# Performance work log

Hardware: AMD Instinct MI355X
Metric: run time of the kernel (lower is better)

Reference implementation:

```python
import math
import jax
import jax.numpy as jnp
from jax import lax

D_MODEL = 2048
BATCH = 8
SEQ = 2048
DEPTH = 2

GRID_W = 64
CTX_LEN = 256
EPS = 1e-6
N_SUB = 3
N_MOD = 3 * N_SUB
D_FF = 5632
MIX_WIDTH = D_MODEL
S5_WIDTH = D_MODEL // 2
S5_GROUP = 16
S5_GROUPS = S5_WIDTH // S5_GROUP
S5_STATE = 64
NA_HEADS = 8
NA_HEAD_DIM = 128
NA_WIDTH = NA_HEADS * NA_HEAD_DIM
NA_KH_MAX = 8
NA_KW = 16
EVEN_IN = S5_WIDTH + 3 * NA_WIDTH
HY_WIDTH = D_MODEL // 2
HY_ORDER = 2
HY_SHORT = 3
HY_BANDS = 16
HY_EMB = 1 + 2 * HY_BANDS
HY_HIDDEN = 64
HY_N_MID = 2
HY_DECAY_TARGET = 1e-2
HY_FAST_PCT = 0.3
HY_SLOW_PCT = 1.5
HY_FILTER_STD = 0.007
SSD_INNER = D_MODEL // 2
SSD_HEAD_DIM = 64
SSD_HEADS = SSD_INNER // SSD_HEAD_DIM
SSD_GROUPS = 4
SSD_STATE = 128
SSD_CONV = 3
SSD_CHUNK = 128
SSD_BC = SSD_GROUPS * SSD_STATE
SSD_XBC = SSD_INNER + 2 * SSD_BC
ODD_IN = 3 * HY_WIDTH + SSD_INNER + SSD_XBC + 2 * SSD_HEADS
F32 = jnp.float32


def _rmsnorm(x, g):
    xf = x.astype(F32)
    y = xf * lax.rsqrt(jnp.mean(xf * xf, axis=-1, keepdims=True) + EPS)
    return (y * g.astype(F32)).astype(x.dtype)


def _pre(h, g, m, i):
    return _rmsnorm(h, g) * (1 + m[:, 3 * i + 1]) + m[:, 3 * i]


def _swiglu(h, wg, wu, wd):
    return (jax.nn.silu(h @ wg) * (h @ wu)) @ wd


def _dwconv(u, w, b):
    k = w.shape[0]
    y = lax.conv_general_dilated(u, w[:, None, :].astype(u.dtype), (1,), [(k // 2, k // 2)],
                                 dimension_numbers=('NWC', 'WIO', 'NWC'),
                                 feature_group_count=u.shape[-1])
    return y + b.astype(u.dtype)


def _lin_combine(left, right):
    a_l, b_l = left
    a_r, b_r = right
    return a_l * a_r, a_r * b_l + b_r


def _s5_discretize(a_re, a_im, log_dt, b_re, b_im):
    lam = lax.complex(a_re.astype(F32), a_im.astype(F32))
    dt = jnp.exp(log_dt.astype(F32))[:, None]
    a_bar = jnp.exp(lam * dt)
    b_bar = ((a_bar - 1.0) / lam)[..., None] * lax.complex(b_re.astype(F32), b_im.astype(F32))
    return a_bar, b_bar


def _s5_scan(u, a_bar, b_bar, s0, reverse):
    if reverse:
        u = jnp.flip(u, 1)
    bu = jnp.einsum('gph,blgh->blgp', b_bar, u.astype(jnp.complex64))
    if s0 is not None:
        bu = bu.at[:, 0].add(a_bar * s0)
    a = jnp.broadcast_to(a_bar, (1,) + bu.shape[1:])
    _, s = lax.associative_scan(_lin_combine, (a, bu), axis=1)
    final = s[:, -1]
    if reverse:
        s = jnp.flip(s, 1)
    return s, final


def _s5_readout(c_mat, s):
    return jnp.einsum('ghp,blgp->blgh', c_mat, s).real


def _s5_mixer(uc, ul, a_re, a_im, log_dt, b_re, b_im, c_re, c_im, d, glu_w, glu_b, ctx_out):
    def grp(u):
        return u.astype(F32).reshape(u.shape[0], u.shape[1], S5_GROUPS, S5_GROUP)
    uc, ul = grp(uc), grp(ul)
    d = d.astype(F32)
    yl = d * ul
    yc = d * uc if ctx_out else None
    for k, rev in ((0, False), (1, True)):
        a_bar, b_bar = _s5_discretize(a_re[k], a_im[k], log_dt[k], b_re[k], b_im[k])
        c_mat = lax.complex(c_re[k].astype(F32), c_im[k].astype(F32))
        sc, fin = _s5_scan(uc, a_bar, b_bar, None, rev)
        sl, _ = _s5_scan(ul, a_bar, b_bar, fin, rev)
        yl = yl + _s5_readout(c_mat, sl)
        if ctx_out:
            yc = yc + _s5_readout(c_mat, sc)

    def glu(y):
        y = jax.nn.gelu(y.reshape(y.shape[0], y.shape[1], S5_WIDTH))
        return y * jax.nn.sigmoid(y @ glu_w.astype(F32) + glu_b.astype(F32))
    return (glu(yc) if ctx_out else None), glu(yl)


def _split_qkv(p):
    qkv = p[..., S5_WIDTH:].reshape(p.shape[0], p.shape[1], 3, NA_HEADS, NA_HEAD_DIM)
    return qkv[:, :, 0], qkv[:, :, 1], qkv[:, :, 2]


def _na_latent(q, k, v, kc, vc, rpb):
    bsz, length, heads, hd = q.shape
    rows = length // GRID_W
    kh = min(NA_KH_MAX, rows)
    scale = hd ** -0.5
    qg = q.reshape(bsz, rows, GRID_W, heads, hd)
    kg = k.reshape(bsz, rows, GRID_W, heads, hd)
    vg = v.reshape(bsz, rows, GRID_W, heads, hd)
    col = jnp.arange(GRID_W)
    cs = jnp.clip(col - NA_KW // 2, 0, GRID_W - NA_KW)
    col_mask = (col[None, :] >= cs[:, None]) & (col[None, :] < cs[:, None] + NA_KW)
    dc_idx = jnp.clip(col[None, :] - col[:, None] + NA_KW - 1, 0, 2 * NA_KW - 2)
    rpb_c = rpb.astype(F32)[:, :, dc_idx]
    n_loc = kh * GRID_W

    def row_block(r):
        rs = jnp.clip(r - kh // 2, 0, rows - kh)
        qr = lax.dynamic_index_in_dim(qg, r, axis=1, keepdims=False)
        kr = lax.dynamic_slice_in_dim(kg, rs, kh, axis=1)
        vr = lax.dynamic_slice_in_dim(vg, rs, kh, axis=1)
        dr_idx = rs + jnp.arange(kh) - r + NA_KH_MAX - 1
        bias = jnp.transpose(rpb_c[:, dr_idx], (0, 2, 1, 3))
        s_loc = jnp.einsum('bqhd,bjkhd->bhqjk', qr, kr).astype(F32) * scale + bias[None]
        s_loc = jnp.where(col_mask[None, None, :, None, :], s_loc, -jnp.inf)
        s_ctx = jnp.einsum('bqhd,bchd->bhqc', qr, kc).astype(F32) * scale
        p = jax.nn.softmax(jnp.concatenate([s_loc.reshape(bsz, heads, GRID_W, n_loc), s_ctx], -1), axis=-1)
        p_loc = p[..., :n_loc].reshape(bsz, heads, GRID_W, kh, GRID_W).astype(v.dtype)
        p_ctx = p[..., n_loc:].astype(v.dtype)
        return (jnp.einsum('bhqjk,bjkhd->bqhd', p_loc, vr)
                + jnp.einsum('bhqc,bchd->bqhd', p_ctx, vc))

    out = lax.map(row_block, jnp.arange(rows))
    return jnp.transpose(out, (1, 0, 2, 3, 4)).reshape(bsz, length, heads * hd)


def _attend_dense(q, k, v):
    s = jnp.einsum('bqhd,bkhd->bhqk', q, k).astype(F32) * q.shape[-1] ** -0.5
    p = jax.nn.softmax(s, axis=-1).astype(v.dtype)
    return jnp.einsum('bhqk,bkhd->bqhd', p, v).reshape(q.shape[0], q.shape[1], -1)


def _even_mixer(hc, hl, w_in, w_out, s5_params, rpb, ctx_out):
    pc = hc @ w_in
    pl = hl @ w_in
    s5_c, s5_l = _s5_mixer(pc[..., :S5_WIDTH], pl[..., :S5_WIDTH], *s5_params, ctx_out)
    qc, kc, vc = _split_qkv(pc)
    ql, kl, vl = _split_qkv(pl)
    yl = jnp.concatenate([s5_l, _na_latent(ql, kl, vl, kc, vc, rpb)], axis=-1) @ w_out
    if not ctx_out:
        return None, yl
    yc = jnp.concatenate([s5_c, _attend_dense(qc, kc, vc)], axis=-1) @ w_out
    return yc, yl


def _hyena_filters(length, w_in, b_in, w_mid, b_mid, w_out, freq):
    t = jnp.linspace(0.0, 1.0, length, dtype=F32)[:, None]
    w = 2.0 * math.pi * jnp.arange(length, dtype=F32)[:, None] / length
    f = jnp.linspace(1e-4, HY_BANDS - 1, HY_BANDS, dtype=F32)[None, :]
    z = jnp.concatenate([t, jnp.cos(f * w), -jnp.sin(f * w)], axis=-1)
    freq = freq.astype(F32)
    h = jnp.sin(freq * (z @ w_in.astype(F32) + b_in.astype(F32)))
    for i in range(HY_N_MID):
        h = jnp.sin(freq * (h @ w_mid[i].astype(F32) + b_mid[i].astype(F32)))
    h = (h @ w_out.astype(F32)).reshape(length, HY_ORDER, 2, HY_WIDTH)
    max_decay = math.log(HY_DECAY_TARGET) / HY_FAST_PCT
    min_decay = math.log(HY_DECAY_TARGET) / HY_SLOW_PCT
    deltas = jnp.abs(jnp.linspace(min_decay, max_decay, HY_WIDTH, dtype=F32))
    decay = jnp.exp(-t * deltas[None, :])
    return h * decay[:, None, None, :]


def _bidir_fftconv(u, h_fwd, h_bwd, bias):
    length, ch = h_fwd.shape
    n = 2 * length
    k = jnp.concatenate([h_fwd, jnp.zeros((1, ch), F32), jnp.flip(h_bwd[1:], 0)], axis=0)
    uf = jnp.fft.rfft(u.astype(F32), n=n, axis=1)
    kf = jnp.fft.rfft(k, n=n, axis=0)
    y = jnp.fft.irfft(uf * kf[None], n=n, axis=1)[:, :length]
    return y + u.astype(F32) * bias.astype(F32)


def _hyena(p, short_w, short_b, w_in, b_in, w_mid, b_mid, w_out, freq, fbias):
    x1, x2, v = jnp.split(_dwconv(p, short_w, short_b).astype(F32), 3, axis=-1)
    h = _hyena_filters(p.shape[1], w_in, b_in, w_mid, b_mid, w_out, freq)
    z = x1 * _bidir_fftconv(v, h[:, 0, 0], h[:, 0, 1], fbias[0])
    return x2 * _bidir_fftconv(z, h[:, 1, 0], h[:, 1, 1], fbias[1])


def _ssd_chunked(x, dt, a, b, c, s0, with_output):
    bsz, length = x.shape[:2]
    q = min(SSD_CHUNK, length)
    nc = length // q
    e = SSD_HEADS // SSD_GROUPS
    xdt = (x * dt[..., None]).reshape(bsz, nc, q, SSD_GROUPS, e, SSD_HEAD_DIM)
    cum = jnp.cumsum((dt * a).reshape(bsz, nc, q, SSD_GROUPS, e), axis=2)
    bq = b.reshape(bsz, nc, q, SSD_GROUPS, SSD_STATE)
    xdt_w = xdt * jnp.exp(cum[:, :, -1:] - cum)[..., None]
    states = jnp.einsum('bcsgn,bcsgep->bcgepn', bq, xdt_w)
    chunk_decay = jnp.exp(cum[:, :, -1])
    if s0 is None:
        s0 = jnp.zeros((bsz, SSD_GROUPS, e, SSD_HEAD_DIM, SSD_STATE), F32)

    def step(s, inp):
        st, dec = inp
        return s * dec[..., None, None] + st, s
    s_final, s_prev = lax.scan(step, s0, (jnp.moveaxis(states, 1, 0), jnp.moveaxis(chunk_decay, 1, 0)))
    if not with_output:
        return None, s_final
    cq = c.reshape(bsz, nc, q, SSD_GROUPS, SSD_STATE)
    seg = cum[:, :, :, None] - cum[:, :, None, :]
    tri = jnp.tril(jnp.ones((q, q), bool))[None, None, :, :, None, None]
    lmat = jnp.exp(jnp.where(tri, seg, -jnp.inf))
    cb = jnp.einsum('bclgn,bcsgn->bclsg', cq, bq)
    y_diag = jnp.einsum('bclsge,bcsgep->bclgep', cb[..., None] * lmat, xdt)
# ... rest of the reference not shown
```

## Files before the change

kernel.hip:

```cpp
#include <hip/hip_runtime.h>
#include <cstdio>
#include <cstdint>
#define REP_CODE -1
namespace pg8 {
#define PG8_LAS __attribute__((address_space(3)))
typedef unsigned short bf16_t;
typedef short bf16x8 __attribute__((ext_vector_type(8)));
typedef float f32x4 __attribute__((ext_vector_type(4)));
typedef unsigned u32x4 __attribute__((ext_vector_type(4)));
constexpr int BM = 256, BK = 64, HALF = 128, HTB = HALF * BK * 2  , STAGE_BYTES = 8 * HTB, NXCD = 8, WGM = 8;

__host__ __device__ __forceinline__ int lds_byte(int r, int c) { const int st = (r >> 4) * 2 + (c >> 5), rr = r & 15, cc = c & 31, ob = rr * 64 + cc * 2; return st * 1024 + (ob ^ (((ob >> 9) & 1) << 5)); }
__host__ __device__ __forceinline__ void stage_rc(int b, int& R, int& C) { const int st = b / 1024, sb = b % 1024, swz = sb ^ (((sb >> 9) & 1) << 5); R = (st >> 1) * 16 + swz / 64; C = (st & 1) * 32 + (swz % 64) / 2; }
__host__ __device__ __forceinline__ int perm32(int rho) { const int n = rho >> 4, i = rho & 15; return 8 * (i >> 2) + 4 * n + (i & 3); }

struct Unit { int pm, pn, kq; };
struct Gemm { const bf16_t* A; const bf16_t* Bt; int M, N, K; int ld = 0; int kcb = 0; };


struct StaticOrder {
    int nM, nN, nwg, G, c;
    __host__ __device__ void init(int M, int N, int G_, int c_) { nM = M / BM; nN = N / BM; nwg = nM * nN; G = G_; c = c_; }
    __host__ __device__ bool next(int i, Unit& u) const {
        const long L = (long)i * G + c; if (L >= nwg) return false;
// ... 472 lines not shown
constexpr size_t WS_FILT = WS_MIX + (size_t)MT * DM * 2;
constexpr size_t WS_SCR = WS_FILT + (size_t)2 * 1024 * 4096 * 4;
constexpr size_t WS_G = WS_SCR, WS_VT = WS_G + (size_t)MT * 1024 * 2;
constexpr size_t WS_S5KF = WS_VT + (size_t)64 * 128 * (SEQ + CTXL) * 2;
constexpr size_t WS_S5W = WS_S5KF + (size_t)64 * 2 * 64 * 256 * 4;
constexpr size_t WS_S5V = WS_S5W + (size_t)64 * 256 * 1024 * 2;
constexpr size_t WS_S5SLOC = WS_S5V + (size_t)64 * 1024 * 256 * 2;
constexpr size_t WS_S5SIN = WS_S5SLOC + (size_t)64 * 288 * 256 * 4;
constexpr size_t WS_SCR0_END = WS_S5SIN + (size_t)64 * 288 * 256 * 2;
constexpr size_t SZ_CM = (size_t)1024 * ML * 2;
constexpr size_t WS_X1C = WS_SCR, WS_X2C = WS_X1C + SZ_CM, WS_VC = WS_X2C + SZ_CM, WS_ZC = WS_VC + SZ_CM, WS_XBC = WS_ZC + SZ_CM, WS_DT = WS_XBC + (size_t)MT * XBC_LD * 2, WS_SCR1_END = WS_DT + (size_t)MT * 32 * 4;
constexpr size_t WS_YS = WS_H;
constexpr size_t WS_PART = (WS_SCR0_END > WS_SCR1_END ? WS_SCR0_END : WS_SCR1_END);
constexpr size_t WS_H3 = WS_PART + (size_t)4 * MC * DM * 4;
constexpr size_t WS_XS16 = WS_H3 + (size_t)SEQ * 64 * 4;
constexpr size_t WS_END = WS_XS16 + (size_t)ML * DM * 2;
static_assert(WS_END <= (size_t)1152 * MiB, "workspace map exceeds the guaranteed d_ws size");
static_assert((size_t)2 * ML * 1024 * 2 <= (size_t)MT * DM * 2, "YS fits in H");
constexpr int CW_TMO = 0, CW_BAR = 4096, CW_XRANK = 8192, CW_CMAX = 16384, CW_CMAX_EV = CW_CMAX + 4 * 2 * DFF, CW_CMAX_OD = CW_CMAX_EV + EVEN_IN, CW_CMAX_END = CW_CMAX_OD + ODD_INP;
static_assert(CW_CMAX_END * 4 <= (int)CTL_ZERO_BYTES, "control words");
constexpr int RING_BYTES = 131072, SCR_BYTES = 139264, LDSCTL_OFF = SCR_BYTES, MISC_OFF = LDSCTL_OFF + 320, LDS_BYTES = 147456;

__device__ __forceinline__ float bf2f(unsigned v) { return __uint_as_float(v << 16); }
__device__ __forceinline__ unsigned f2bf(float f) { unsigned u = __float_as_uint(f); return (u + 0x7fffu + ((u >> 16) & 1u)) >> 16; }
__device__ __forceinline__ unsigned pk2(float lo, float hi) { return f2bf(lo) | (f2bf(hi) << 16); }
__device__ __forceinline__ float wave_sum(float v) {
#pragma unroll
    for (int o = 1; o < 64; o <<= 1) v += __shfl_xor(v, o);
    return v;
}
__device__ __forceinline__ float wave_max(float v) {
#pragma unroll
    for (int o = 1; o < 64; o <<= 1) v = fmaxf(v, __shfl_xor(v, o));
    return v;
}
__device__ __forceinline__ float silu_f(float x) { return x / (1.0f + __expf(-x)); }
__device__ __forceinline__ float rdlane(float v, int l) { return __int_as_float(__builtin_amdgcn_readlane(__float_as_int(v), l)); }

#ifndef I8_INPROJ
#define I8_INPROJ 1
#endif
#ifndef F8_DOWN
#define F8_DOWN 1
#endif
#define NSPLIT (F8_DOWN ? 2 : 4)
#ifndef EXP_A
#define EXP_A 0
#endif
#define I8_EV ((I8_INPROJ) & 1)
#define I8_OD (((I8_INPROJ) >> 1) & 1)
#ifndef SPLIT_CTX
#define SPLIT_CTX 1
#endif
#ifndef EMU_GU
#define EMU_GU 0
#endif
#ifndef EMU_D
#define EMU_D 0
#endif
__device__ __forceinline__ float q_e4m3(float x) {
    const float ax = fabsf(x);
    if (ax < 0.015625f) return rintf(x * 512.0f) * (1.0f / 512.0f);
    unsigned u = __float_as_uint(x); u += 0x7FFFFu + ((u >> 20) & 1u); u &= 0xFFF00000u; const float r = __uint_as_float(u);
    return fabsf(r) > 448.0f ? copysignf(448.0f, x) : r;
}
struct Args { const float* in[N_IN]; float* out; unsigned char* ws; int ph_lo, ph_hi; };
struct Frame {
    LAS unsigned char* lds; const float* const* in; float* out; unsigned char* ws;
    int tid, lane, wave, gw, ngw, G, xcd, xrank;
};

__device__ __forceinline__ void transpose_item(const float* W, int K, int N, bf16* WT, int k0, int n0, int drow0, LAS float* scr, int lane, float wscale = 0.f) {
#pragma unroll
    for (int i = 0; i < 32; ++i) { const int kk = 2 * i + (lane >> 5); float wv = __builtin_nontemporal_load(W + (size_t)(k0 + kk) * N + n0 + (lane & 31)); if (wscale > 0.f) wv = q_e4m3(wv * wscale) / wscale; else if (wscale < 0.f) { const float st = 5.5f * 0.02209708691f / 127.0f; wv = fminf(fmaxf(rintf(wv / st), -127.f), 127.f) * st; } scr[kk * 33 + (lane & 31)] = wv; }
    asm volatile("s_waitcnt lgkmcnt(0)" ::: "memory");
    const int c = lane & 7;
#pragma unroll
    for (int j = 0; j < 4; ++j) { const int n = (lane >> 3) + 8 * j; const LAS float* s = scr + (8 * c) * 33 + n;
        v4u o; o.x = pk2(s[0 * 33], s[1 * 33]); o.y = pk2(s[2 * 33], s[3 * 33]); o.z = pk2(s[4 * 33], s[5 * 33]); o.w = pk2(s[6 * 33], s[7 * 33]);
        *(v4u*)(WT + (size_t)(drow0 + n) * K + k0 + 8 * c) = o; }
    asm volatile("s_waitcnt lgkmcnt(0)" ::: "memory");
}
#ifndef REP_CODE
#define REP_CODE -1
#endif
#define P0REP(code) for (int _pr = 0; _pr < ((code) == REP_CODE ? 2 : 1); ++_pr)
__device__ __forceinline__ void transpose_f8_item(const float* W, int K, int N, unsigned char* WT, int k0, int n0, LAS float* scr, int lane, float wscale) {
#pragma unroll
    for (int i = 0; i < 32; ++i) { const int kk = 2 * i + (lane >> 5); scr[kk * 33 + (lane & 31)] = __builtin_nontemporal_load(W + (size_t)(k0 + kk) * N + n0 + (lane & 31)) * wscale; }
    asm volatile("s_waitcnt lgkmcnt(0)" ::: "memory");
    const int c = lane & 7;
#pragma unroll
    for (int j = 0; j < 4; ++j) { const int n = (lane >> 3) + 8 * j; const LAS float* sp = scr + (8 * c) * 33 + n;
        *(v2u*)(WT + (size_t)(n0 + n) * K + k0 + 8 * c) = (v2u){pg8::pack4_fp8(sp[0], sp[33], sp[66], sp[99]), pg8::pack4_fp8(sp[132], sp[165], sp[198], sp[231])}; }
    asm volatile("s_waitcnt lgkmcnt(0)" ::: "memory");
}
__device__ __forceinline__ void p0_prologue(Frame& F) {
    LAS float* scr = (LAS float*)(F.lds + F.wave * 16384);
    const float* const* in = F.in; unsigned char* ws = F.ws; const int lane = F.lane;
    constexpr int I_FFN1 = (DM / 64) * (DFF / 32);
    constexpr int I_FFN = 4 * I_FFN1;
    constexpr int I_EVIN = (DM / 64) * (EVEN_IN / 32), I_EVOUT = (DM / 64) * (DM / 32), I_GLU = (1024 / 64) * (1024 / 32), I_ODIN = (DM / 64) * (ODD_IN / 32), I_ODOUT = I_EVOUT;
    constexpr int NITEMS = I_FFN + I_EVOUT + I_GLU + I_ODOUT + I_EVIN + I_ODIN;
    P0REP(1001) for (int it = F.gw; it < NITEMS; it += F.ngw) {
        int r = it;
        if (r < I_FFN) { const int lab = r / I_FFN1, rr = r % I_FFN1; const int nblk = DM / 32, kb = rr / nblk, nb = rr % nblk;
            if (F8_DOWN) transpose_f8_item(in[I_WD] + (size_t)lab * DFF * DM, DFF, DM, ws + WS_WD + (size_t)lab * SZ_WD, kb * 64, nb * 32, scr, lane, 1024.f);
            else transpose_item(in[I_WD] + (size_t)lab * DFF * DM, DFF, DM, (bf16*)(ws + WS_WD + (size_t)lab * SZ_WD), kb * 64, nb * 32, nb * 32, scr, lane, EMU_D ? 1024.f : 0.f);
            continue; }
        r -= I_FFN;
        if (r < I_EVOUT) { const int nblk = DM / 32; transpose_item(in[I_EVWOUT], DM, DM, (bf16*)(ws + WS_WEVOUT), (r / nblk) * 64, (r % nblk) * 32, (r % nblk) * 32, scr, lane); continue; }
        r -= I_EVOUT;
        if (r < I_GLU) { const int nblk = 1024 / 32; transpose_item(in[I_GLUW], 1024, 1024, (bf16*)(ws + WS_WGLU), (r / nblk) * 64, (r % nblk) * 32, (r % nblk) * 32, scr, lane); continue; }
        r -= I_GLU;
        if (r < I_ODOUT) { const int nblk = DM / 32; transpose_item(in[I_ODWOUT], DM, DM, (bf16*)(ws + WS_WODOUT), (r / nblk) * 64, (r % nblk) * 32, (r % nblk) * 32, scr, lane); continue; }
        r -= I_ODOUT;
        if (r < I_EVIN) { if (I8_EV && !EXP_A) continue; const int nblk = EVEN_IN / 32; transpose_item(in[I_EVWIN], DM, EVEN_IN, (bf16*)(ws + WS_WEVIN), (r / nblk) * 64, (r % nblk) * 32, (r % nblk) * 32, scr, lane); continue; }
        r -= I_EVIN;
        if (!I8_OD) { const int nblk = ODD_IN / 32; transpose_item(in[I_ODWIN], DM, ODD_IN, (bf16*)(ws + WS_WODIN), (r / nblk) * 64, (r % nblk) * 32, (r % nblk) * 32, scr, lane); }
    }
    { v4u* z = (v4u*)(ws + WS_WODIN + (size_t)ODD_IN * DM * (I8_OD ? 1 : 2)); const int nz = (ODD_INP - ODD_IN) * DM * (I8_OD ? 1 : 2) / 16;
      for (int i = F.gw * 64 + lane; i < nz; i += F.ngw * 64) z[i] = (v4u){0u, 0u, 0u, 0u}; }
    { LAS float* sv = scr;
      P0REP(1003) for (int it = F.gw; it < 2 * 72 * 32; it += F.ngw) {
          const int kc = it & 31, cb = (it >> 5) % 72, l = it / (72 * 32);
          for (int idx = lane; idx < 9 * 64; idx += 64) { const int r = idx >> 6, kk = idx & 63; const float v = r < 8 ? in[I_C][r * DM + kc * 64 + kk] : in[I_CCTX][kc * 64 + kk]; sv[idx] = silu_f(v); }
          asm volatile("s_waitcnt lgkmcnt(0)" ::: "memory");
          f32x4 acc[9];
#pragma unroll
          for (int r = 0; r < 9; ++r) acc[r] = (f32x4){0.f, 0.f, 0.f, 0.f};
          const float* wp = in[I_MODW] + ((size_t)l * DM + kc * 64) * NMODC + cb * 256 + lane * 4;
#pragma unroll 16
          for (int kk = 0; kk < 64; ++kk) { const f32x4 w = __builtin_nontemporal_load((const f32x4*)(wp + (size_t)kk * NMODC));
#pragma unroll
              for (int r = 0; r < 9; ++r) acc[r] += w * sv[r * 64 + kk]; }
          float* op = (float*)(ws + WS_MODP) + ((size_t)(l * 32 + kc) * 9) * NMODC + cb * 256 + lane * 4;
#pragma unroll
          for (int r = 0; r < 9; ++r) *(f32x4*)(op + (size_t)r * NMODC) = acc[r];
          asm volatile("s_waitcnt lgkmcnt(0)" ::: "memory");
      } }
    { const float PI2 = 6.283185307179586f; float* H3 = (float*)(ws + WS_H3); LAS float* hl = scr; LAS float* zl = hl + 64;
      P0REP(1004) for (int pos = F.gw; pos < SEQ; pos += F.ngw) {
          const float w = PI2 * (float)pos / 2048.0f, tt = (float)pos / 2047.0f;
          if (lane < 32) { const int i = lane & 15; const float f = 1e-4f + (float)i * ((15.0f - 1e-4f) / 15.0f); const float a = f * w; zl[lane] = lane < 16 ? cosf(a) : -sinf(a); }
          asm volatile("s_waitcnt lgkmcnt(0)" ::: "memory");
          float pre = in[I_HYBIN][lane] + tt * in[I_HYWIN][lane];
#pragma unroll 4
          for (int e = 0; e < 32; e += 4) { const f32x4 z4 = *(const LAS f32x4*)(zl + e);
              pre += z4.x * in[I_HYWIN][(1 + e) * 64 + lane] + z4.y * in[I_HYWIN][(2 + e) * 64 + lane] + z4.z * in[I_HYWIN][(3 + e) * 64 + lane] + z4.w * in[I_HYWIN][(4 + e) * 64 + lane]; }
          const float fr = in[I_HYFREQ][lane]; float hv = sinf(fr * pre);
#pragma unroll
          for (int l2 = 0; l2 < 2; ++l2) { hl[lane] = hv; asm volatile("s_waitcnt lgkmcnt(0)" ::: "memory");
              float p0 = in[I_HYBMID][l2 * 64 + lane]; const float* wm = in[I_HYWMID] + l2 * 4096 + lane;
#pragma unroll 8
              for (int i = 0; i < 64; i += 4) { const f32x4 a0 = *(const LAS f32x4*)(hl + i); p0 += a0.x * wm[i * 64] + a0.y * wm[(i + 1) * 64] + a0.z * wm[(i + 2) * 64] + a0.w * wm[(i + 3) * 64]; }
              asm volatile("s_waitcnt lgkmcnt(0)" ::: "memory");
              hv = sinf(fr * p0); }
          H3[(size_t)pos * 64 + lane] = hv;
      } }
    { unsigned* CM = (unsigned*)(ws + WS_CTL);
      constexpr int NI_GU = 8 * 32 * 22, NI_EV = 32 * 16, NI_OD = 32 * 25;
      P0REP(1002) for (int it = F.gw; it < NI_GU + (I8_INPROJ ? NI_EV + NI_OD : 0); it += F.ngw) {
          const float* W; int N, nb, kc, mode; unsigned* cm;
          if (it < NI_GU) { nb = it % 22; kc = (it / 22) & 31; const int mm = it / (22 * 32); mode = 1 + (mm & 1); W = (mode == 1 ? in[I_WG] : in[I_WU]) + (size_t)(mm >> 1) * DM * DFF; N = DFF; cm = CM + CW_CMAX + (mm >> 1) * 2 * DFF; }
          else if (it < NI_GU + NI_EV) { if (!I8_EV) continue; const int r = it - NI_GU; nb = r & 15; kc = r >> 4; mode = 0; W = in[I_EVWIN]; N = EVEN_IN; cm = CM + CW_CMAX_EV; }
          else { if (!I8_OD) continue; const int r = it - NI_GU - NI_EV; nb = r % 25; kc = r / 25; mode = 0; W = in[I_ODWIN]; N = ODD_IN; cm = CM + CW_CMAX_OD; }
          const int n0 = nb * 256 + lane * 4;
          if (n0 < N) { const float* wp = W + (size_t)(kc * 64) * N + n0; f32x4 mx = (f32x4){0.f, 0.f, 0.f, 0.f};
#pragma unroll 16
              for (int kk = 0; kk < 64; ++kk) { const f32x4 w = *(const f32x4*)(wp + (size_t)kk * N); mx.x = fmaxf(mx.x, fabsf(w.x)); mx.y = fmaxf(mx.y, fabsf(w.y)); mx.z = fmaxf(mx.z, fabsf(w.z)); mx.w = fmaxf(mx.w, fabsf(w.w)); }
              unsigned* cp = cm + (mode == 0 ? n0 : (n0 >> 7) * 256 + (n0 & 127) + (mode - 1) * 128);
              atomicMax(cp, __float_as_uint(mx.x)); atomicMax(cp + 1, __float_as_uint(mx.y)); atomicMax(cp + 2, __float_as_uint(mx.z)); atomicMax(cp + 3, __float_as_uint(mx.w)); } } }
}
__device__ __forceinline__ void p1_filter_proj(Frame& F) {
    const float* const* in = F.in; unsigned char* ws = F.ws; const int lane = F.lane;
    const float* H3 = (const float*)(ws + WS_H3); float* FILT = (float*)(ws + WS_FILT); LAS float* hl = (LAS float*)(F.lds + F.wave * 16384);
    const float min_decay = -3.0701134573253943f, max_decay = -15.350567286626972f;
    for (int item = F.gw; item < 128 * 64; item += F.ngw) {
        const int pb = item >> 6, cbk = item & 63, col = cbk * 64 + lane;
#pragma unroll
        for (int p = 0; p < 16; ++p) hl[p * 64 + lane] = H3[(size_t)(16 * pb + p) * 64 + lane];
        asm volatile("s_waitcnt lgkmcnt(0)" ::: "memory");
        float acc[16];
#pragma unroll
        for (int p = 0; p < 16; ++p) acc[p] = 0.f;
        const float* wo = in[I_HYWOUT] + col;
#pragma unroll 4
        for (int i = 0; i < 64; i += 4) { const float w0 = wo[i * 4096], w1 = wo[(i + 1) * 4096], w2 = wo[(i + 2) * 4096], w3 = wo[(i + 3) * 4096];
#pragma unroll
            for (int p = 0; p < 16; ++p) { const f32x4 h4 = *(const LAS f32x4*)(hl + p * 64 + i); acc[p] += h4.x * w0 + h4.y * w1 + h4.z * w2 + h4.w * w3; } }
        const int o = col >> 11, d = (col >> 10) & 1, c = col & 1023;
        const float delta = fabsf(min_decay + (float)c * ((max_decay - min_decay) / 1023.0f));
        float* fp = FILT + (size_t)(o * 1024 + c) * 4096;
#pragma unroll
        for (int p = 0; p < 16; ++p) { const int pos = 16 * pb + p; const float val = acc[p] * expf(-((float)pos / 2047.0f) * delta);
            if (d == 0) fp[2047 + pos] = val; else if (pos >= 1) fp[2047 - pos] = val; }
        asm volatile("s_waitcnt lgkmcnt(0)" ::: "memory");
    }
}
__device__ __forceinline__ void p1_modred(Frame& F) {
    const float* MP = (const float*)(F.ws + WS_MODP); float* MV = (float*)(F.ws + WS_MODV);
    for (int i = blockIdx.x * 512 + F.tid; i < 2 * 9 * NMODC; i += F.G * 512) {
        const int col = i % NMODC, r = (i / NMODC) % 9, l = i / (9 * NMODC); float s = F.in[I_MODB][l * NMODC + col];
#pragma unroll
        for (int kc = 0; kc < 32; ++kc) s += MP[((size_t)(l * 32 + kc) * 9 + r) * NMODC + col];
        MV[i] = s; }
}
__device__ __forceinline__ void quant_item(const float* W, int N, int k0, int n0, int drow0, const unsigned* cmax, float* cs, unsigned char* WT, LAS float* scr, int lane) {
    const float cm = fmaxf(__uint_as_float(cmax[drow0 + (lane & 31)]), 1e-30f), isc = 127.0f / cm;
    if (k0 == 0 && lane < 32) cs[drow0 + lane] = cm * (1.0f / 127.0f);
#pragma unroll
    for (int i = 0; i < 32; ++i) { const int kk = 2 * i + (lane >> 5); scr[kk * 33 + (lane & 31)] = rintf(__builtin_nontemporal_load(W + (size_t)(k0 + kk) * N + n0 + (lane & 31)) * isc); }
    asm volatile("s_waitcnt lgkmcnt(0)" ::: "memory");
    const int c = lane & 7;
#pragma unroll
    for (int j = 0; j < 4; ++j) { const int n = (lane >> 3) + 8 * j; const LAS float* sp = scr + (8 * c) * 33 + n; unsigned lo = 0u, hi = 0u;
#pragma unroll
        for (int q = 0; q < 4; ++q) { lo |= ((unsigned)((int)sp[q * 33]) & 255u) << (8 * q); hi |= ((unsigned)((int)sp[(4 + q) * 33]) & 255u) << (8 * q); }
        *(v2u*)(WT + (size_t)(drow0 + n) * DM + k0 + 8 * c) = (v2u){lo, hi}; }
    asm volatile("s_waitcnt lgkmcnt(0)" ::: "memory");
}
__device__ __forceinline__ void p1_quant_weights(Frame& F) {
    LAS float* scr = (LAS float*)(F.lds + F.wave * 16384); const float* const* in = F.in; unsigned char* ws = F.ws; const int lane = F.lane;
    const unsigned* CM = (const unsigned*)(ws + WS_CTL);
    constexpr int I1 = (DM / 64) * (DFF / 32), NI_GU = 8 * I1, NI_EV = (DM / 64) * (EVEN_IN / 32), NI_OD = (DM / 64) * (ODD_IN / 32);
    constexpr int NI_ALL = NI_GU + (I8_INPROJ ? NI_EV + NI_OD : 0);
    for (int it0 = F.gw; it0 < NI_ALL; it0 += F.ngw) { const int it = NI_ALL - 1 - it0;
        if (it < NI_GU) { const int mm = it / I1, rr = it % I1, mat = mm & 1, lab = mm >> 1, nblk = DFF / 32, kb = rr / nblk, n0 = (rr % nblk) * 32;
            quant_item((mat == 0 ? in[I_WG] : in[I_WU]) + (size_t)lab * DM * DFF, DFF, kb * 64, n0, (n0 >> 7) * 256 + (n0 & 127) + mat * 128, CM + CW_CMAX + lab * 2 * DFF, (float*)(ws + WS_CS) + lab * 2 * DFF, ws + WS_WGU + (size_t)lab * SZ_WGU8, scr, lane); }
        else if (it < NI_GU + NI_EV) { if (!I8_EV) continue; const int r = it - NI_GU, nblk = EVEN_IN / 32; quant_item(in[I_EVWIN], EVEN_IN, (r / nblk) * 64, (r % nblk) * 32, (r % nblk) * 32, CM + CW_CMAX_EV, (float*)(ws + WS_CS2), ws + WS_WEVIN, scr, lane); }
        else { if (!I8_OD) continue; const int r = it - NI_GU - NI_EV, nblk = ODD_IN / 32; quant_item(in[I_ODWIN], ODD_IN, (r / nblk) * 64, (r % nblk) * 32, (r % nblk) * 32, CM + CW_CMAX_OD, (float*)(ws + WS_CS2) + EVEN_IN, ws + WS_WODIN, scr, lane); }
    }
}
#define PN_C(j) (8 * (F.lane + 64 * ((j) >> 1)) + 4 * ((j) & 1))
__device__ __forceinline__ void pn_load16(const bf16* p, int lane, v4u (&q)[4]) {
#pragma unroll
    for (int jj = 0; jj < 4; ++jj) q[jj] = *(const v4u*)(p + 8 * (lane + 64 * jj));
}
__device__ __forceinline__ void pn_unpack16(const v4u (&q)[4], f32x4 (&v)[8]) {
#pragma unroll
    for (int jj = 0; jj < 4; ++jj) { v[2 * jj] = (f32x4){bf2f(q[jj].x & 0xffffu), bf2f(q[jj].x >> 16), bf2f(q[jj].y & 0xffffu), bf2f(q[jj].y >> 16)}; v[2 * jj + 1] = (f32x4){bf2f(q[jj].z & 0xffffu), bf2f(q[jj].z >> 16), bf2f(q[jj].w & 0xffffu), bf2f(q[jj].w >> 16)}; }
}
__device__ __forceinline__ void prenorm_phase(Frame& F, const float* xl, const float* xc, int rows, int layer, int sub, int fold_part = 0, const bf16* xl16 = nullptr) {
    const float* g = F.in[I_NORMG] + (layer * 3 + sub) * DM; const float* MV = (const float*)(F.ws + WS_MODV) + (size_t)layer * 9 * NMODC; bf16* H = (bf16*)(F.ws + WS_H);
    const int rows16 = xl16 != nullptr ? min(rows, ML) : 0; v4u qn[4];
    if (F.gw < rows16) pn_load16(xl16 + (size_t)F.gw * DM, F.lane, qn);
    for (int row = F.gw; row < rows; row += F.ngw) {
        const float* xr = row < ML ? xl + (size_t)row * DM : xc + (size_t)(row - ML) * DM; const int r = row < ML ? row / SEQ : 8;
        const float* sh = MV + (size_t)r * NMODC + (3 * sub) * DM; const float* sc = sh + DM;
        f32x4 v[8]; float s = 0.f;
        if (row < rows16) { pn_unpack16(qn, v); if (row + F.ngw < rows16) pn_load16(xl16 + (size_t)(row + F.ngw) * DM, F.lane, qn); }
        else {
#pragma unroll
            for (int j = 0; j < 8; ++j) v[j] = *(const f32x4*)(xr + PN_C(j)); }
#pragma unroll
        for (int j = 0; j < 8; ++j) s += (v[j].x * v[j].x + v[j].y * v[j].y) + (v[j].z * v[j].z + v[j].w * v[j].w);
        if (fold_part && row >= ML) { const float* pp = (const float*)(F.ws + WS_PART) + (size_t)(row - ML) * DM; s = 0.f; float* xo = (float*)(F.ws + WS_XS) + (size_t)row * DM;
#pragma unroll
            for (int j = 0; j < 8; ++j) { const int c = PN_C(j); { f32x4 ps = *(const f32x4*)(pp + c) + *(const f32x4*)(pp + (size_t)MC * DM + c); if (fold_part == 4) ps += *(const f32x4*)(pp + (size_t)2 * MC * DM + c) + *(const f32x4*)(pp + (size_t)3 * MC * DM + c); v[j] += ps; }
                s += (v[j].x * v[j].x + v[j].y * v[j].y) + (v[j].z * v[j].z + v[j].w * v[j].w); *(f32x4*)(xo + c) = v[j]; } }
        const float rstd = 1.0f / sqrtf(wave_sum(s) * (1.0f / DM) + EPS);
#pragma unroll
        for (int j = 0; j < 8; ++j) { const int c = PN_C(j); const f32x4 gg = *(const f32x4*)(g + c), ss = *(const f32x4*)(sc + c), hh = *(const f32x4*)(sh + c);
            v[j] = (v[j] * rstd * gg) * (ss + 1.0f) + hh; }
#pragma unroll
        for (int jj = 0; jj < 4; ++jj) { const f32x4 y0 = v[2 * jj], y1 = v[2 * jj + 1]; *(v4u*)(H + (size_t)row * DM + 8 * (F.lane + 64 * jj)) = (v4u){pk2(y0.x, y0.y), pk2(y0.z, y0.w), pk2(y1.x, y1.y), pk2(y1.z, y1.w)}; }
    }
}
__device__ __forceinline__ void prenorm8_phase(Frame& F, const float* xl, const float* xc, int rows, int layer, int sub, bool copy_ctx = false, int fold_part = 0, const bf16* xl16 = nullptr) {
    const float* g = F.in[I_NORMG] + (layer * 3 + sub) * DM; const float* MV = (const float*)(F.ws + WS_MODV) + (size_t)layer * 9 * NMODC; unsigned char* H8 = (unsigned char*)(F.ws + WS_H); float* RS = (float*)(F.ws + WS_RS);
    const int rows16 = xl16 != nullptr ? min(rows, ML) : 0; v4u qn[4];
    if (F.gw < rows16) pn_load16(xl16 + (size_t)F.gw * DM, F.lane, qn);
    for (int row = F.gw; row < rows; row += F.ngw) {
        const float* xr = row < ML ? xl + (size_t)row * DM : xc + (size_t)(row - ML) * DM; const int r = row < ML ? row / SEQ : 8;
        const float* sh = MV + (size_t)r * NMODC + (3 * sub) * DM; const float* sc = sh + DM;
        f32x4 v[8]; float s = 0.f;
        if (row < rows16) { pn_unpack16(qn, v); if (row + F.ngw < rows16) pn_load16(xl16 + (size_t)(row + F.ngw) * DM, F.lane, qn); }
        else {
#pragma unroll
            for (int j = 0; j < 8; ++j) v[j] = *(const f32x4*)(xr + PN_C(j)); }
#pragma unroll
        for (int j = 0; j < 8; ++j) s += (v[j].x * v[j].x + v[j].y * v[j].y) + (v[j].z * v[j].z + v[j].w * v[j].w);
        if (fold_part && row >= ML) { const float* pp = (const float*)(F.ws + WS_PART) + (size_t)(row - ML) * DM; s = 0.f;
#pragma unroll
            for (int j = 0; j < 8; ++j) { const int c = PN_C(j); { f32x4 ps = *(const f32x4*)(pp + c) + *(const f32x4*)(pp + (size_t)MC * DM + c); if (fold_part == 4) ps += *(const f32x4*)(pp + (size_t)2 * MC * DM + c) + *(const f32x4*)(pp + (size_t)3 * MC * DM + c); v[j] += ps; }
// ... 676 lines not shown
}

#ifndef MK_ONE_LAUNCH
#define MK_ONE_LAUNCH 1
#endif
#ifndef RUN_MASK
#define RUN_MASK 0xFFFFFFFFu
#endif
constexpr int NPH = 29;
#define REPS(code) (((code) == REP_CODE) ? 2 : 1)
#define REPEAT(code, ...) do { for (int _r = 0; _r < REPS(code); ++_r) { __VA_ARGS__; if (_r + 1 < REPS(code)) __syncthreads(); } } while (0)
__global__ void __launch_bounds__(NWAVES * 64, 2) mega_fwd(Args args) {
    extern __shared__ __attribute__((aligned(16))) unsigned char lds_raw[];
    Frame F;
    F.lds = (LAS unsigned char*)lds_raw; F.in = args.in; F.out = args.out; F.ws = args.ws;
    F.tid = threadIdx.x; F.lane = F.tid & 63; F.wave = __builtin_amdgcn_readfirstlane(F.tid >> 6); F.G = gridDim.x;
    F.gw = blockIdx.x * NWAVES + F.wave; F.ngw = F.G * NWAVES;
    volatile LAS unsigned* MISC = (volatile LAS unsigned*)(F.lds + MISC_OFF);
    for (int u = F.tid; u < (LDS_BYTES - LDSCTL_OFF) / 4; u += NWAVES * 64) ((LAS unsigned*)(F.lds + LDSCTL_OFF))[u] = 0u;
    __syncthreads();
    unsigned* ctl = (unsigned*)(args.ws + WS_CTL);
    if (F.tid == 0) { const unsigned x = xb_xcc_id() & 7u; MISC[16] = x; MISC[17] = __hip_atomic_fetch_add(ctl + CW_XRANK + 64 * x, 1u, __ATOMIC_RELAXED, __HIP_MEMORY_SCOPE_AGENT); }
    __syncthreads();
    F.xcd = __builtin_amdgcn_readfirstlane((int)MISC[16]); F.xrank = __builtin_amdgcn_readfirstlane((int)MISC[17]);
    XcdBarrier bar; bar.bar = ctl + CW_BAR; bar.x = 0; bar.st = nullptr;
    const int lo = args.ph_lo, hi = args.ph_hi;
    if (hi - lo > 1) bar = xcd_barrier_post(ctl + CW_BAR, MISC + 8);
#define IN(k) (lo <= (k) && (k) < hi)
#define SEAM(k) do { if ((k) + 1 < hi) { xcd_barrier(bar); if (REP_CODE == 9999) xcd_barrier(bar); } } while (0)
    unsigned char* ws = args.ws;
    bf16* H = (bf16*)(ws + WS_H); bf16* BIG = (bf16*)(ws + WS_BIG); bf16* MIX = (bf16*)(ws + WS_MIX); float* XS = (float*)(ws + WS_XS);
    const float* MV0 = (const float*)(ws + WS_MODV); const float* MV1 = MV0 + (size_t)9 * NMODC;
    LAS unsigned char* ring = F.lds; bf16* XS16 = (bf16*)(ws + WS_XS);

#define GEMM_GATEUP(lab, Mrows) do { pg8::Gemm g{H, (const bf16*)(ws + WS_WGU + (size_t)(lab) * SZ_WGU8), (Mrows), 2 * DFF, DM / 2}; pg8::StaticOrder S; S.init((Mrows), 2 * DFF, F.G, (int)blockIdx.x); \
        pg8::EpiSwigluI8 E{BIG, DFF, (const float*)(ws + WS_RS), (const float*)(ws + WS_CS) + (size_t)(lab) * 2 * DFF}; pg8::gemm_phase<pg8::EpiSwigluI8, pg8::StaticOrder, true, true, true>(ring, g, S, E); } while (0)
#if F8_DOWN
#define GEMM_DOWN(lab, Mrows, bL, bC, mv, gi, sc) do { pg8::Gemm g{BIG, (const bf16*)(ws + WS_WD + (size_t)(lab) * SZ_WD), ML, DM, DFF / 2}; pg8::StaticOrder S; S.init(ML, DM, F.G, (int)blockIdx.x); \
        pg8::EpiResid16 E{(lab) == 0 ? (bL) : nullptr, (lab) == 0 ? nullptr : XS16, (bC), XS16, XS, (mv), (gi), (sc) * (1.0f / 8192.0f)}; pg8::gemm_phase<pg8::EpiResid16, pg8::StaticOrder, true, true, false, true>(ring, g, S, E); \
        if ((Mrows) > ML) { __syncthreads(); pg8::Gemm g2{BIG, (const bf16*)(ws + WS_WD + (size_t)(lab) * SZ_WD), MT, DM, DFF / 4, DFF / 2, DFF / 2}; pg8::SplitCtxOrder S2{F.G, (int)blockIdx.x, 2}; \
            pg8::EpiResidPart E2{(float*)(ws + WS_PART), (mv), (gi), (sc) * (1.0f / 8192.0f)}; pg8::gemm_phase<pg8::EpiResidPart, pg8::SplitCtxOrder, true, true, false, true>(ring, g2, S2, E2); } } while (0)
#else
#define GEMM_DOWN(lab, Mrows, bL, bC, mv, gi, sc) do { const int m1_ = SPLIT_CTX ? ML : (Mrows); pg8::Gemm g{BIG, (const bf16*)(ws + WS_WD + (size_t)(lab) * SZ_WD), m1_, DM, DFF}; pg8::StaticOrder S; S.init(m1_, DM, F.G, (int)blockIdx.x); \
        pg8::EpiResid E{(bL), (bC), XS, (mv), (gi), (sc)}; pg8::gemm_phase<pg8::EpiResid, pg8::StaticOrder, true, true>(ring, g, S, E); \
        if (SPLIT_CTX && (Mrows) > ML) { __syncthreads(); pg8::Gemm g2{BIG, (const bf16*)(ws + WS_WD + (size_t)(lab) * SZ_WD), MT, DM, DFF / 4, DFF, (DFF / 4) * 2}; pg8::SplitCtxOrder S2{F.G, (int)blockIdx.x, 4}; \
            pg8::EpiResidPart E2{(float*)(ws + WS_PART), (mv), (gi), (sc)}; pg8::gemm_phase<pg8::EpiResidPart, pg8::SplitCtxOrder, true, true>(ring, g2, S2, E2); } } while (0)
#endif

#ifdef ONLY_PH
#define PH(k, ...) if ((k) == ONLY_PH && lo <= (k) && (k) < hi) { __VA_ARGS__; SEAM(k); }
#else
#define PH(k, ...) if (lo <= (k) && (k) < hi) { __VA_ARGS__; SEAM(k); }
#endif
    PH(0, { REPEAT(0, p0_prologue(F)); REPEAT(1000, s5_prep_items(F)); })
    PH(1, { p1_modred(F); REPEAT(1006, p1_filter_proj(F)); REPEAT(1005, p1_quant_weights(F)); })
    PH(2, REPEAT(2, prenorm8_phase(F, F.in[I_X], F.in[I_CTX], MT, 0, 0, true)))
    PH(3, REPEAT(3, GEMM_GATEUP(0, MT)))
    PH(4, GEMM_DOWN(0, MT, F.in[I_X], F.in[I_CTX], MV0, 2, 0.5f))
#if I8_EV
    PH(5, prenorm8_phase(F, XS, XS + (size_t)ML * DM, MT, 0, 1, false, SPLIT_CTX, XS16))
#else
    PH(5, prenorm_phase(F, XS, XS + (size_t)ML * DM, MT, 0, 1, SPLIT_CTX, XS16))
#endif
#if I8_EV
    PH(6, { { pg8::Gemm g{H, (const bf16*)(ws + WS_WEVIN), MT, 3072, DM / 2}; pg8::StaticOrder S; S.init(MT, 3072, F.G, (int)blockIdx.x);
              pg8::EpiPlainI8 E{BIG, EVEN_LD, nullptr, (const float*)(ws + WS_RS), (const float*)(ws + WS_CS2)}; pg8::gemm_phase<pg8::EpiPlainI8, pg8::StaticOrder, true, true, true>(ring, g, S, E); }
            { pg8::Gemm g{(const bf16*)(ws + WS_WEVIN + (size_t)3072 * DM), H, 1024, MT, DM / 2}; pg8::StaticOrder S; S.init(1024, MT, F.G, F.G - 1 - (int)blockIdx.x);
              pg8::EpiVT8 E{(bf16*)(ws + WS_VT), (const float*)(ws + WS_RS), (const float*)(ws + WS_CS2) + 3072}; pg8::gemm_phase<pg8::EpiVT8, pg8::StaticOrder, true, true, true>(ring, g, S, E); } })
#else
    PH(6, { pg8::Gemm g{H, (const bf16*)(ws + WS_WEVIN), MT, EVEN_IN, DM}; pg8::StaticOrder S; S.init(MT, EVEN_IN, F.G, (int)blockIdx.x);
            pg8::EpiPlain E{BIG, EVEN_LD, nullptr}; pg8::gemm_phase<pg8::EpiPlain, pg8::StaticOrder, true, true>(ring, g, S, E); })
#endif
    PH(7, { REPEAT(70, s5_statein_phase(F)); if (!I8_EV) vt_transpose_phase(F); })
    PH(8, { s5_chain_phase(F); REPEAT(81, na_mfma_phase(F)); })
    PH(9, REPEAT(9, s5_out_phase(F)))
    PH(10, { pg8::Gemm g{(const bf16*)(ws + WS_G), (const bf16*)(ws + WS_WGLU), MT, 1024, 1024}; pg8::StaticOrder S; S.init(MT, 1024, F.G, (int)blockIdx.x);
            pg8::EpiGlu E{(const bf16*)(ws + WS_G), F.in[I_GLUB], MIX}; pg8::gemm_phase<pg8::EpiGlu, pg8::StaticOrder, true, true>(ring, g, S, E); })
    PH(11, { pg8::Gemm g{MIX, (const bf16*)(ws + WS_WEVOUT), MT, DM, DM}; pg8::StaticOrder S; S.init(MT, DM, F.G, (int)blockIdx.x);
            pg8::EpiResid16 E{nullptr, XS16, XS + (size_t)ML * DM, XS16, XS, MV0, 5, 1.0f}; pg8::gemm_phase<pg8::EpiResid16, pg8::StaticOrder, true, true>(ring, g, S, E); })
    PH(12, prenorm8_phase(F, XS, XS + (size_t)ML * DM, MT, 0, 2, false, 0, XS16))
    PH(13, GEMM_GATEUP(1, MT))
    PH(14, GEMM_DOWN(1, MT, XS, XS + (size_t)ML * DM, MV0, 8, 0.5f))
    PH(15, prenorm8_phase(F, XS, XS + (size_t)ML * DM, MT, 1, 0, false, SPLIT_CTX, XS16))
    PH(16, GEMM_GATEUP(2, MT))
    PH(17, GEMM_DOWN(2, MT, XS, XS + (size_t)ML * DM, MV1, 2, 0.5f))
#if I8_OD
    PH(18, prenorm8_phase(F, XS, XS + (size_t)ML * DM, MT, 1, 1, false, SPLIT_CTX, XS16))
#else
    PH(18, prenorm_phase(F, XS, XS + (size_t)ML * DM, MT, 1, 1, SPLIT_CTX, XS16))
#endif
#if I8_OD
    PH(19, { pg8::Gemm g{H, (const bf16*)(ws + WS_WODIN), MT, ODD_INP, DM / 2}; pg8::OddInOrder S; S.init(F.G, (int)blockIdx.x);
            pg8::EpiPlainI8 E{BIG, ODD_LD, (float*)(ws + WS_DT), (const float*)(ws + WS_RS), (const float*)(ws + WS_CS2) + EVEN_IN}; pg8::gemm_phase<pg8::EpiPlainI8, pg8::OddInOrder, true, true, true>(ring, g, S, E); })
#else
    PH(19, { pg8::Gemm g{H, (const bf16*)(ws + WS_WODIN), MT, ODD_INP, DM}; pg8::OddInOrder S; S.init(F.G, (int)blockIdx.x);
            pg8::EpiPlain E{BIG, ODD_LD, (float*)(ws + WS_DT)}; pg8::gemm_phase<pg8::EpiPlain, pg8::OddInOrder, true, true>(ring, g, S, E); })
#endif
#ifdef DT_EXACT_PROBE
    PH(20, { dt_exact_phase(F); REPEAT(190, hyena_prep_phase(F)); REPEAT(191, ssd_prep_phase(F)); })
#else
    PH(20, { REPEAT(190, hyena_prep_phase(F)); REPEAT(191, ssd_prep_phase(F)); })
#endif
    PH(21, { REPEAT(200, ssd_mfma_phase(F)); REPEAT(201, hyena_mfma_phase(F, 0)); })
    PH(22, { REPEAT(210, hyena_mfma_phase(F, 1)); REPEAT(211, ssd_out_phase(F)); })
    PH(23, hyena_untranspose_phase(F))
    PH(24, { pg8::Gemm g{MIX, (const bf16*)(ws + WS_WODOUT), ML, DM, DM}; pg8::StaticOrder S; S.init(ML, DM, F.G, (int)blockIdx.x);
            pg8::EpiResid16 E{nullptr, XS16, XS + (size_t)ML * DM, XS16, XS, MV1, 5, 1.0f}; pg8::gemm_phase<pg8::EpiResid16, pg8::StaticOrder, true, true>(ring, g, S, E); })
    PH(25, prenorm8_phase(F, XS, XS + (size_t)ML * DM, ML, 1, 2, false, 0, XS16))
// ... 33 lines not shown
```

Before: 5.023 ms.

## Quantize gate/up weights in one pass with block-local column max

```diff
diff --git a/kernel.hip b/kernel.hip
--- a/kernel.hip
+++ b/kernel.hip
@@ -548,6 +548,9 @@
 #ifndef SPLIT_CTX
 #define SPLIT_CTX 1
 #endif
+#ifndef GU_ONEPASS
+#define GU_ONEPASS 1
+#endif
 #ifndef EMU_GU
 #define EMU_GU 0
 #endif
@@ -591,9 +594,10 @@
         *(v2u*)(WT + (size_t)(n0 + n) * K + k0 + 8 * c) = (v2u){pg8::pack4_fp8(sp[0], sp[33], sp[66], sp[99]), pg8::pack4_fp8(sp[132], sp[165], sp[198], sp[231])}; }
     asm volatile("s_waitcnt lgkmcnt(0)" ::: "memory");
 }
-__device__ __forceinline__ void p0_prologue(Frame& F) {
+__device__ __forceinline__ void p0_prologue(Frame& F, int part) {
     LAS float* scr = (LAS float*)(F.lds + F.wave * 16384);
     const float* const* in = F.in; unsigned char* ws = F.ws; const int lane = F.lane;
+    if (part == 0) {
     constexpr int I_FFN1 = (DM / 64) * (DFF / 32);
     constexpr int I_FFN = 4 * I_FFN1;
     constexpr int I_EVIN = (DM / 64) * (EVEN_IN / 32), I_EVOUT = (DM / 64) * (DM / 32), I_GLU = (1024 / 64) * (1024 / 32), I_ODIN = (DM / 64) * (ODD_IN / 32), I_ODOUT = I_EVOUT;
@@ -635,6 +639,21 @@
           for (int r = 0; r < 9; ++r) *(f32x4*)(op + (size_t)r * NMODC) = acc[r];
           asm volatile("s_waitcnt lgkmcnt(0)" ::: "memory");
       } }
+    { unsigned* CM = (unsigned*)(ws + WS_CTL);
+      constexpr int NI_GU = 8 * 32 * 22, NI_EV = 32 * 16, NI_OD = 32 * 25;
+      P0REP(1002) for (int it = (GU_ONEPASS ? NI_GU : 0) + F.gw; it < NI_GU + (I8_INPROJ ? NI_EV + NI_OD : 0); it += F.ngw) {
+          const float* W; int N, nb, kc, mode; unsigned* cm;
+          if (it < NI_GU) { nb = it % 22; kc = (it / 22) & 31; const int mm = it / (22 * 32); mode = 1 + (mm & 1); W = (mode == 1 ? in[I_WG] : in[I_WU]) + (size_t)(mm >> 1) * DM * DFF; N = DFF; cm = CM + CW_CMAX + (mm >> 1) * 2 * DFF; }
+          else if (it < NI_GU + NI_EV) { if (!I8_EV) continue; const int r = it - NI_GU; nb = r & 15; kc = r >> 4; mode = 0; W = in[I_EVWIN]; N = EVEN_IN; cm = CM + CW_CMAX_EV; }
+          else { if (!I8_OD) continue; const int r = it - NI_GU - NI_EV; nb = r % 25; kc = r / 25; mode = 0; W = in[I_ODWIN]; N = ODD_IN; cm = CM + CW_CMAX_OD; }
+          const int n0 = nb * 256 + lane * 4;
+          if (n0 < N) { const float* wp = W + (size_t)(kc * 64) * N + n0; f32x4 mx = (f32x4){0.f, 0.f, 0.f, 0.f};
+#pragma unroll 16
+              for (int kk = 0; kk < 64; ++kk) { const f32x4 w = *(const f32x4*)(wp + (size_t)kk * N); mx.x = fmaxf(mx.x, fabsf(w.x)); mx.y = fmaxf(mx.y, fabsf(w.y)); mx.z = fmaxf(mx.z, fabsf(w.z)); mx.w = fmaxf(mx.w, fabsf(w.w)); }
+              unsigned* cp = cm + (mode == 0 ? n0 : (n0 >> 7) * 256 + (n0 & 127) + (mode - 1) * 128);
+              atomicMax(cp, __float_as_uint(mx.x)); atomicMax(cp + 1, __float_as_uint(mx.y)); atomicMax(cp + 2, __float_as_uint(mx.z)); atomicMax(cp + 3, __float_as_uint(mx.w)); } } }
+    }
+    if (part == 1) {
     { const float PI2 = 6.283185307179586f; float* H3 = (float*)(ws + WS_H3); LAS float* hl = scr; LAS float* zl = hl + 64;
       P0REP(1004) for (int pos = F.gw; pos < SEQ; pos += F.ngw) {
           const float w = PI2 * (float)pos / 2048.0f, tt = (float)pos / 2047.0f;
@@ -654,19 +673,7 @@
               hv = sinf(fr * p0); }
           H3[(size_t)pos * 64 + lane] = hv;
       } }
-    { unsigned* CM = (unsigned*)(ws + WS_CTL);
-      constexpr int NI_GU = 8 * 32 * 22, NI_EV = 32 * 16, NI_OD = 32 * 25;
-      P0REP(1002) for (int it = F.gw; it < NI_GU + (I8_INPROJ ? NI_EV + NI_OD : 0); it += F.ngw) {
-          const float* W; int N, nb, kc, mode; unsigned* cm;
-          if (it < NI_GU) { nb = it % 22; kc = (it / 22) & 31; const int mm = it / (22 * 32); mode = 1 + (mm & 1); W = (mode == 1 ? in[I_WG] : in[I_WU]) + (size_t)(mm >> 1) * DM * DFF; N = DFF; cm = CM + CW_CMAX + (mm >> 1) * 2 * DFF; }
-          else if (it < NI_GU + NI_EV) { if (!I8_EV) continue; const int r = it - NI_GU; nb = r & 15; kc = r >> 4; mode = 0; W = in[I_EVWIN]; N = EVEN_IN; cm = CM + CW_CMAX_EV; }
-          else { if (!I8_OD) continue; const int r = it - NI_GU - NI_EV; nb = r % 25; kc = r / 25; mode = 0; W = in[I_ODWIN]; N = ODD_IN; cm = CM + CW_CMAX_OD; }
-          const int n0 = nb * 256 + lane * 4;
-          if (n0 < N) { const float* wp = W + (size_t)(kc * 64) * N + n0; f32x4 mx = (f32x4){0.f, 0.f, 0.f, 0.f};
-#pragma unroll 16
-              for (int kk = 0; kk < 64; ++kk) { const f32x4 w = *(const f32x4*)(wp + (size_t)kk * N); mx.x = fmaxf(mx.x, fabsf(w.x)); mx.y = fmaxf(mx.y, fabsf(w.y)); mx.z = fmaxf(mx.z, fabsf(w.z)); mx.w = fmaxf(mx.w, fabsf(w.w)); }
-              unsigned* cp = cm + (mode == 0 ? n0 : (n0 >> 7) * 256 + (n0 & 127) + (mode - 1) * 128);
-              atomicMax(cp, __float_as_uint(mx.x)); atomicMax(cp + 1, __float_as_uint(mx.y)); atomicMax(cp + 2, __float_as_uint(mx.z)); atomicMax(cp + 3, __float_as_uint(mx.w)); } } }
+    }
 }
 __device__ __forceinline__ void p1_filter_proj(Frame& F) {
     const float* const* in = F.in; unsigned char* ws = F.ws; const int lane = F.lane;
@@ -721,12 +728,58 @@
     const unsigned* CM = (const unsigned*)(ws + WS_CTL);
     constexpr int I1 = (DM / 64) * (DFF / 32), NI_GU = 8 * I1, NI_EV = (DM / 64) * (EVEN_IN / 32), NI_OD = (DM / 64) * (ODD_IN / 32);
     constexpr int NI_ALL = NI_GU + (I8_INPROJ ? NI_EV + NI_OD : 0);
-    for (int it0 = F.gw; it0 < NI_ALL; it0 += F.ngw) { const int it = NI_ALL - 1 - it0;
+    for (int it0 = F.gw; it0 < NI_ALL - (GU_ONEPASS ? NI_GU : 0); it0 += F.ngw) { const int it = NI_ALL - 1 - it0;
         if (it < NI_GU) { const int mm = it / I1, rr = it % I1, mat = mm & 1, lab = mm >> 1, nblk = DFF / 32, kb = rr / nblk, n0 = (rr % nblk) * 32;
             quant_item((mat == 0 ? in[I_WG] : in[I_WU]) + (size_t)lab * DM * DFF, DFF, kb * 64, n0, (n0 >> 7) * 256 + (n0 & 127) + mat * 128, CM + CW_CMAX + lab * 2 * DFF, (float*)(ws + WS_CS) + lab * 2 * DFF, ws + WS_WGU + (size_t)lab * SZ_WGU8, scr, lane); }
         else if (it < NI_GU + NI_EV) { if (!I8_EV) continue; const int r = it - NI_GU, nblk = EVEN_IN / 32; quant_item(in[I_EVWIN], EVEN_IN, (r / nblk) * 64, (r % nblk) * 32, (r % nblk) * 32, CM + CW_CMAX_EV, (float*)(ws + WS_CS2), ws + WS_WEVIN, scr, lane); }
         else { if (!I8_OD) continue; const int r = it - NI_GU - NI_EV, nblk = ODD_IN / 32; quant_item(in[I_ODWIN], ODD_IN, (r / nblk) * 64, (r % nblk) * 32, (r % nblk) * 32, CM + CW_CMAX_OD, (float*)(ws + WS_CS2) + EVEN_IN, ws + WS_WODIN, scr, lane); }
     }
+}
+constexpr int QP_RS = 4112;
+__device__ __forceinline__ const float* qp_src(const float* const* in, int unit, int kb, int lane) {
+    const int mm = unit / 176, nb = unit % 176; return ((mm & 1) == 0 ? in[I_WG] : in[I_WU]) + (size_t)(mm >> 1) * DM * DFF + (size_t)kb * DFF + nb * 32 + (lane & 31);
+}
+__device__ __forceinline__ void p1_quant_gateup(Frame& F) {
+    const float* const* in = F.in; unsigned char* ws = F.ws; const int lane = F.lane, tid = F.tid, w = F.wave;
+    LAS unsigned char* L = F.lds; LAS float* wm = (LAS float*)(F.lds + 32 * QP_RS);
+    constexpr int NU = 8 * 176;
+    const int kb = w * 256 + (lane >> 5);
+    float pre[32];
+    if ((int)blockIdx.x < NU) { const float* W = qp_src(in, blockIdx.x, kb, lane);
+#pragma unroll
+        for (int i = 0; i < 32; ++i) pre[i] = __builtin_nontemporal_load(W + (size_t)(2 * i) * DFF); }
+    for (int unit = blockIdx.x; unit < NU; unit += F.G) {
+        const int mm = unit / 176, nb = unit % 176, mat = mm & 1, lab = mm >> 1, n0 = nb * 32;
+        const float* W = qp_src(in, unit, kb, lane);
+        __syncthreads();
+        float mx = 0.f; LAS unsigned char* lw = L + (lane & 31) * QP_RS + 2 * kb;
+#pragma unroll
+        for (int i = 0; i < 32; ++i) { const unsigned hb = f2bf(pre[i]); mx = fmaxf(mx, fabsf(bf2f(hb))); *(LAS unsigned short*)(lw + 4 * i) = (unsigned short)hb; }
+#pragma unroll 32
+        for (int i = 32; i < 128; ++i) { const float v = __builtin_nontemporal_load(W + (size_t)(2 * i) * DFF); const unsigned hb = f2bf(v); mx = fmaxf(mx, fabsf(bf2f(hb))); *(LAS unsigned short*)(lw + 4 * i) = (unsigned short)hb; }
+        mx = fmaxf(mx, __shfl_xor(mx, 32));
+        if (lane < 32) wm[w * 32 + lane] = mx;
+        __syncthreads();
+        if (unit + F.G < NU) { const float* Wn = qp_src(in, unit + F.G, kb, lane);
+#pragma unroll
+            for (int i = 0; i < 32; ++i) pre[i] = __builtin_nontemporal_load(Wn + (size_t)(2 * i) * DFF); }
+        unsigned char* WT = ws + WS_WGU + (size_t)lab * SZ_WGU8; float* cs = (float*)(ws + WS_CS) + lab * 2 * DFF;
+        for (int idx = tid; idx < 32 * 256; idx += 512) { const int n = idx >> 8, kg = idx & 255;
+            float cm = wm[n];
+#pragma unroll
+            for (int ww = 1; ww < 8; ++ww) cm = fmaxf(cm, wm[ww * 32 + n]);
+            cm = fmaxf(cm, 1e-30f); const float isc = 127.0f / cm;
+            const v4u q = *(const LAS v4u*)(L + n * QP_RS + 16 * kg);
+            const unsigned qq[4] = {q.x, q.y, q.z, q.w}; unsigned o[2] = {0u, 0u};
+#pragma unroll
+            for (int e = 0; e < 4; ++e) {
+                const unsigned a = __float_as_uint(fmaf(bf2f(qq[e] & 0xffffu), isc, 12582912.0f)) & 255u, b = __float_as_uint(fmaf(bf2f(qq[e] >> 16), isc, 12582912.0f)) & 255u;
+                o[e >> 1] |= (a | (b << 8)) << (16 * (e & 1)); }
+            const int nn = n0 + n, drow = (nn >> 7) * 256 + (nn & 127) + mat * 128;
+            *(v2u*)(WT + (size_t)drow * DM + 8 * kg) = (v2u){o[0], o[1]};
+            if (kg == 0) cs[drow] = cm * (1.0f / 127.0f); }
+    }
+    __syncthreads();
 }
 #define PN_C(j) (8 * (F.lane + 64 * ((j) >> 1)) + 4 * ((j) & 1))
 __device__ __forceinline__ void pn_load16(const bf16* p, int lane, v4u (&q)[4]) {
@@ -1509,8 +1562,8 @@
 #else
 #define PH(k, ...) if (lo <= (k) && (k) < hi) { __VA_ARGS__; SEAM(k); }
 #endif
-    PH(0, { REPEAT(0, p0_prologue(F)); REPEAT(1000, s5_prep_items(F)); })
-    PH(1, { p1_modred(F); REPEAT(1006, p1_filter_proj(F)); REPEAT(1005, p1_quant_weights(F)); })
+    PH(0, { if ((F.wave & 1) == 0) { p0_prologue(F, 0); p0_prologue(F, 1); s5_prep_items(F); } else { p0_prologue(F, 1); s5_prep_items(F); p0_prologue(F, 0); } })
+    PH(1, { p1_modred(F); REPEAT(1006, p1_filter_proj(F)); REPEAT(1005, p1_quant_weights(F)); if (GU_ONEPASS) p1_quant_gateup(F); })
     PH(2, REPEAT(2, prenorm8_phase(F, F.in[I_X], F.in[I_CTX], MT, 0, 0, true)))
     PH(3, REPEAT(3, GEMM_GATEUP(0, MT)))
     PH(4, GEMM_DOWN(0, MT, F.in[I_X], F.in[I_CTX], MV0, 2, 0.5f))
```

After: 4.962 ms, median of 2. No clear change (-1.2%).
